# Kernel optimization log

Measured on AMD Instinct MI355X. Metric: run time of the kernel, lower is better.

## Reference

```python
"""One inference step (DEPTH layers) of a hybrid decoder with parallel head groups.

Each layer: RMSNorm -> ONE combined input projection whose columns are split into
  retention group  : q, k, v, output gate g   (RET_HEADS heads of width RET_HD)
  short-conv group : B, C, xt                  (CONV_WIDTH channels, CONV_GROUPS channel groups)
Retention (RetNet, multi-scale per-head decay, rotary xPos-style phases, chunkwise
recurrent form, per-head GroupNorm, swish output gate) and the gated short conv
y = B * conv3(C * xt) run side by side on the same normalised input. Their outputs
are concatenated and mapped by ONE output projection, added to the residual; then
RMSNorm -> SwiGLU FFN -> residual. One final RMSNorm.

Inputs:
  x_prompt   (BATCH, SEQ, D_MODEL)          positions 0..SEQ-1, fresh sequences
  x_sample   (DEC_BATCH, DEC_SEQ, D_MODEL)  positions PAST_LEN..PAST_LEN+DEC_SEQ-1
  state_conv (DEPTH, DEC_BATCH, CONV_K-1, CONV_WIDTH)   last 2 conv-input rows
  state_ret  (DEPTH, DEC_BATCH, RET_HEADS, RET_HD, RET_HD) retention state S
  weights with leading DEPTH axis, plus the final norm gain.
Outputs (tuple):
  y_prompt          (BATCH, SEQ, D_MODEL)
  y_sample          (DEC_BATCH, DEC_SEQ, D_MODEL)
  new_conv_prompt   (DEPTH, BATCH, CONV_K-1, CONV_WIDTH)
  new_ret_prompt    (DEPTH, BATCH, RET_HEADS, RET_HD, RET_HD)
  new_conv_sample   (DEPTH, DEC_BATCH, CONV_K-1, CONV_WIDTH)
  new_ret_sample    (DEPTH, DEC_BATCH, RET_HEADS, RET_HD, RET_HD)
"""
import math
import jax, jax.numpy as jnp
from jax import lax
import numpy as np

D_MODEL = 1024
BATCH = 8
SEQ = 2048
DEPTH = 1
DEC_BATCH = 128
DEC_SEQ = 8
PAST_LEN = 16384

MIX_WIDTH = D_MODEL
RET_WIDTH = MIX_WIDTH // 2
RET_HEADS = 4
RET_HD = RET_WIDTH // RET_HEADS
CONV_WIDTH = MIX_WIDTH - RET_WIDTH
CONV_K = 3
RET_CHUNK = 128
ROPE_BASE = 10000.0
D_FF = ((8 * D_MODEL + 3 * 256 - 1) // (3 * 256)) * 256
IN_COLS = 4 * RET_WIDTH + 3 * CONV_WIDTH
NORM_EPS = 1e-6
GN_EPS = 1e-5


def rmsnorm(x, g):
    x32 = x.astype(jnp.float32)
    y = x32 * lax.rsqrt(jnp.mean(x32 * x32, axis=-1, keepdims=True) + NORM_EPS)
    return (y * g.astype(jnp.float32)).astype(x.dtype)


def rotary(t, pos):
    half = t.shape[-1] // 2
    inv = ROPE_BASE ** (-jnp.arange(half, dtype=jnp.float32) / half)
    ang = pos[:, None] * inv[None, :]
    cos = jnp.cos(ang)[None, :, None, :]
    sin = jnp.sin(ang)[None, :, None, :]
    t32 = t.astype(jnp.float32)
    t1, t2 = t32[..., :half], t32[..., half:]
    return jnp.concatenate([t1 * cos - t2 * sin, t1 * sin + t2 * cos], axis=-1)


def retention_chunkwise(q, k, v, state0):
    """Exact retention S_n = gamma S_{n-1} + k_n^T v_n, o_n = q_n S_n, chunkwise.
    q,k,v: (B, L, H, D) float32; state0: (B, H, D, D) float32."""
    B, L, H, D = q.shape
    C = math.gcd(L, RET_CHUNK)
    n = L // C
    log_g = jnp.log1p(-jnp.exp2(-5.0 - jnp.arange(H, dtype=jnp.float32)))
    idx = jnp.arange(C, dtype=jnp.float32)
    diff = idx[:, None] - idx[None, :]
    causal = diff >= 0
    decay = jnp.where(causal[None], jnp.exp(jnp.where(causal, diff, 0.0)[None] * log_g[:, None, None]), 0.0)
    xi = jnp.exp((idx[None, :] + 1.0) * log_g[:, None])
    zeta = jnp.exp((C - 1.0 - idx[None, :]) * log_g[:, None])
    g_chunk = jnp.exp(C * log_g)

    def to_chunks(t):
        return t.reshape(B, n, C, H, D).transpose(1, 0, 3, 2, 4)

    def step(R, xs):
        qc, kc, vc = xs
        scores = jnp.einsum('bhid,bhjd->bhij', qc, kc) * decay[None]
        o = jnp.einsum('bhij,bhjv->bhiv', scores, vc)
        o = o + jnp.einsum('bhid,bhdv->bhiv', qc, R) * xi[None, :, :, None]
        R_new = R * g_chunk[None, :, None, None] + jnp.einsum(
            'bhjd,bhjv->bhdv', kc * zeta[None, :, :, None], vc)
        return R_new, o

    R_fin, o = lax.scan(step, state0, (to_chunks(q), to_chunks(k), to_chunks(v)))
    o = o.transpose(1, 0, 3, 2, 4).reshape(B, L, H, D)
    return o, R_fin


def layer(x, conv_state, ret_state, pos0, norm1_g, w_in, conv_w, ret_gn_g, w_out,
          norm2_g, w_gate, w_up, w_down):
    B, L, _ = x.shape
    h = rmsnorm(x, norm1_g)
    proj = h @ w_in
    splits = np.cumsum([RET_WIDTH] * 4 + [CONV_WIDTH] * 2).tolist()
    q, k, v, g, bg, cg, xt = jnp.split(proj, splits, axis=-1)

    pos = pos0 + jnp.arange(L, dtype=jnp.float32)
    qh = rotary(q.reshape(B, L, RET_HEADS, RET_HD), pos)
    kh = rotary(k.reshape(B, L, RET_HEADS, RET_HD), pos) * (RET_HD ** -0.5)
    vh = v.reshape(B, L, RET_HEADS, RET_HD).astype(jnp.float32)
    o, R_new = retention_chunkwise(qh, kh, vh, ret_state.astype(jnp.float32))
    mu = jnp.mean(o, axis=-1, keepdims=True)
    var = jnp.mean(jnp.square(o - mu), axis=-1, keepdims=True)
    o = ((o - mu) * lax.rsqrt(var + GN_EPS)).reshape(B, L, RET_WIDTH) * ret_gn_g.astype(jnp.float32)
    o_ret = (jax.nn.silu(g.astype(jnp.float32)) * o).astype(x.dtype)

    u = cg * xt
    ext = jnp.concatenate([conv_state.astype(u.dtype), u], axis=1)
    conv_y = sum(conv_w[j] * ext[:, j:j + L] for j in range(CONV_K))
    conv_new = ext[:, L:]
    o_conv = bg * conv_y

    x = x + jnp.concatenate([o_ret, o_conv.astype(x.dtype)], axis=-1) @ w_out

    h2 = rmsnorm(x, norm2_g)
    x = x + (jax.nn.silu(h2 @ w_gate) * (h2 @ w_up)) @ w_down
    return x, conv_new, R_new


def setup_inputs(seed: int = 0) -> dict:
    key = jax.random.key(seed)
    ks = jax.random.split(key, 16)
    f32 = jnp.float32
    nrm = lambda k, s, sc: jax.random.normal(k, s, f32) * sc
    return {
        "x_prompt": nrm(ks[0], (BATCH, SEQ, D_MODEL), 1.0),
        "x_sample": nrm(ks[1], (DEC_BATCH, DEC_SEQ, D_MODEL), 1.0),
        "state_conv": nrm(ks[2], (DEPTH, DEC_BATCH, CONV_K - 1, CONV_WIDTH), 1.0),
        "state_ret": nrm(ks[3], (DEPTH, DEC_BATCH, RET_HEADS, RET_HD, RET_HD), 0.5),
        "norm1_g": 1.0 + nrm(ks[4], (DEPTH, D_MODEL), 0.01),
        "w_in": nrm(ks[5], (DEPTH, D_MODEL, IN_COLS), D_MODEL ** -0.5),
        "conv_w": nrm(ks[6], (DEPTH, CONV_K, CONV_WIDTH), 0.5),
        "ret_gn_g": 1.0 + nrm(ks[7], (DEPTH, RET_WIDTH), 0.01),
        "w_out": nrm(ks[8], (DEPTH, MIX_WIDTH, D_MODEL), MIX_WIDTH ** -0.5),
        "norm2_g": 1.0 + nrm(ks[9], (DEPTH, D_MODEL), 0.01),
        "w_gate": nrm(ks[10], (DEPTH, D_MODEL, D_FF), D_MODEL ** -0.5),
        "w_up": nrm(ks[11], (DEPTH, D_MODEL, D_FF), D_MODEL ** -0.5),
        "w_down": nrm(ks[12], (DEPTH, D_FF, D_MODEL), D_FF ** -0.5),
        "norm_f_g": 1.0 + nrm(ks[13], (D_MODEL,), 0.01),
    }


def reference(x_prompt, x_sample, state_conv, state_ret, norm1_g, w_in, conv_w, ret_gn_g,
              w_out, norm2_g, w_gate, w_up, w_down, norm_f_g):
    hp, hs = x_prompt, x_sample
    cp_list, rp_list, cs_list, rs_list = [], [], [], []
    for l in range(DEPTH):
        params = (norm1_g[l], w_in[l], conv_w[l], ret_gn_g[l], w_out[l],
                  norm2_g[l], w_gate[l], w_up[l], w_down[l])
        conv0 = jnp.zeros((BATCH, CONV_K - 1, CONV_WIDTH), x_prompt.dtype)
        ret0 = jnp.zeros((BATCH, RET_HEADS, RET_HD, RET_HD), jnp.float32)
        hp, cp, rp = layer(hp, conv0, ret0, 0.0, *params)
        hs, cs, rs = layer(hs, state_conv[l], state_ret[l], float(PAST_LEN), *params)
        cp_list.append(cp); rp_list.append(rp); cs_list.append(cs); rs_list.append(rs)
    y_prompt = rmsnorm(hp, norm_f_g)
    y_sample = rmsnorm(hs, norm_f_g)
    new_conv_prompt = jnp.stack(cp_list)
    new_ret_prompt = jnp.stack(rp_list)
    new_conv_sample = jnp.stack(cs_list)
    new_ret_sample = jnp.stack(rs_list)
    return (y_prompt, y_sample, new_conv_prompt, new_ret_prompt, new_conv_sample, new_ret_sample)
```

## Files before the change

### kernel.hip

```cpp
#include <hip/hip_runtime.h>
#include <hip/hip_cooperative_groups.h>
#include <cstdio>
#include <cstdint>
namespace cg = cooperative_groups;
#define MK_N_LAUNCHES 1
namespace pg8 {
#define PG8_LAS __attribute__((address_space(3)))
typedef unsigned short bf16_t;
typedef short bf16x8 __attribute__((ext_vector_type(8)));
typedef float f32x4 __attribute__((ext_vector_type(4)));
typedef unsigned u32x4 __attribute__((ext_vector_type(4)));
constexpr int BM = 256, BK = 64, HALF = 128, HTB = HALF * BK * 2  , STAGE_BYTES = 8 * HTB, NXCD = 8, WGM = 8;

__host__ __device__ __forceinline__ int lds_byte(int r, int c) { const int st = (r >> 4) * 2 + (c >> 5), rr = r & 15, cc = c & 31, ob = rr * 64 + cc * 2; return st * 1024 + (ob ^ (((ob >> 9) & 1) << 5)); }
__host__ __device__ __forceinline__ void stage_rc(int b, int& R, int& C) { const int st = b / 1024, sb = b % 1024, swz = sb ^ (((sb >> 9) & 1) << 5); R = (st >> 1) * 16 + swz / 64; C = (st & 1) * 32 + (swz % 64) / 2; }
__host__ __device__ __forceinline__ int perm32(int rho) { const int n = rho >> 4, i = rho & 15; return 8 * (i >> 2) + 4 * n + (i & 3); }

struct Unit { int pm, pn; };
struct Gemm { const bf16_t* A; const bf16_t* Bt; int M, N, K; };

struct StaticOrder {
    int nM, nN, nwg, G, c;
    __host__ __device__ void init(int M, int N, int G_, int c_) { nM = M / BM; nN = N / BM; nwg = nM * nN; G = G_; c = c_; }
    __host__ __device__ bool next(int i, Unit& u) const {
// ... 96 lines not shown
            PG8_WAIT_V(6); PG8_BAR; PG8_MMA(1, 1, At, B1); PG8_BAR;
            }
        }
        if constexpr (ALIGN_EPI) { if (wr == 0) PG8_BAR; }
        if constexpr (!Epi::AFTER_DRAIN) { E(acc, cur, wr, wc, fr, fq); S.done(cur); }
        if (!has_next) break;
#pragma unroll
        for (int a = 0; a < 2; ++a)
#pragma unroll
            for (int b = 0; b < 2; ++b)
#pragma unroll
                for (int m = 0; m < 4; ++m)
#pragma unroll
                    for (int n = 0; n < 2; ++n) acc[a][b][m][n] = (f32x4){0.f, 0.f, 0.f, 0.f};
        cur = nxt; cA = nA; cB = nB; ++ui;
        if constexpr (ALIGN_EPI) { if (wr == 1) PG8_BAR; }
    }
    PG8_WAIT_V(0);
    if constexpr (!ALIGN_EPI) { if (wr == 0) PG8_BAR; }
    PG8_BAR;
    if constexpr (Epi::AFTER_DRAIN) { E.fused(acc, cur, wr, wc, fr, fq, lds, wid, lane); S.done(cur); }
#undef PG8_SA
#undef PG8_SB
#undef PG8_STAGE
#undef PG8_LDA
#undef PG8_LDB
#undef PG8_MMA
#undef PG8_WAIT_V
#undef PG8_WAIT_L
#undef PG8_BAR
#undef PG8_SCHED
}
}

#ifndef MK_N_LAUNCHES
#define MK_N_LAUNCHES 1
#endif
constexpr int DM = 1024, NPROMPT = 16384, M = 17408, SEQ = 2048;
constexpr int NIN = 3584, PROJW = 3072, FF = 2816, NGU = 5632;
constexpr int NPHASE = 9;
constexpr int NWAVES = 8;
constexpr size_t MiB = 1u << 20;
constexpr size_t WS_WIN = 0, WS_WOUT = 7 * MiB, WS_WGU = 9 * MiB, WS_WDN = 20 * MiB, WS_CS = 26 * MiB, WS_SS2 = 28 * MiB;
constexpr size_t WS_XN = 30 * MiB;
constexpr size_t WS_PROJ = 64 * MiB;
constexpr size_t WS_KV = 166 * MiB;
constexpr size_t WS_RS = 198 * MiB;
constexpr size_t WS_MIX = 214 * MiB;
constexpr size_t WS_END = 248 * MiB;
constexpr int LDS_BYTES = 147456, MISC_OFF = 143360;
constexpr size_t WS_CTL = 29 * MiB + 512 * 1024, CTL_BYTES = 16384;
constexpr size_t OUT_Y = 0, OUT_NCP = (size_t)M * DM, OUT_NRP = OUT_NCP + 8192, OUT_NCS = OUT_NRP + 524288, OUT_NRS = OUT_NCS + 131072;

#define GAS __attribute__((address_space(1)))
#define LAS __attribute__((address_space(3)))
typedef unsigned short bf16;
typedef unsigned v4u __attribute__((ext_vector_type(4)));
typedef unsigned v2u __attribute__((ext_vector_type(2)));
typedef float f32x4 __attribute__((ext_vector_type(4)));
typedef short bf16x8 __attribute__((ext_vector_type(8)));
typedef short s16x4 __attribute__((ext_vector_type(4)));
using pg8::cvt_pk_bf16;
#define LDS_WAIT() asm volatile("s_waitcnt lgkmcnt(0)" ::: "memory")

__device__ __forceinline__ float bf2f(unsigned h) { return __builtin_bit_cast(float, h << 16); }
__device__ __forceinline__ float bflo(unsigned w) { return __builtin_bit_cast(float, w << 16); }
__device__ __forceinline__ float bfhi(unsigned w) { return __builtin_bit_cast(float, w & 0xffff0000u); }
__device__ __forceinline__ v4u pack8(f32x4 a, f32x4 b) { v4u w; w.x = cvt_pk_bf16(a[0], a[1]); w.y = cvt_pk_bf16(a[2], a[3]); w.z = cvt_pk_bf16(b[0], b[1]); w.w = cvt_pk_bf16(b[2], b[3]); return w; }
__device__ __forceinline__ void unpack8(v4u w, f32x4& a, f32x4& b) { a = (f32x4){bflo(w.x), bfhi(w.x), bflo(w.y), bfhi(w.y)}; b = (f32x4){bflo(w.z), bfhi(w.z), bflo(w.w), bfhi(w.w)}; }
__device__ __forceinline__ float wave_sum(float v) {
#pragma unroll
    for (int o = 1; o < 64; o <<= 1) v += __shfl_xor(v, o);
    return v;
}
__device__ __forceinline__ float silu_f(float x) { return x * __builtin_amdgcn_rcpf(1.0f + __builtin_amdgcn_exp2f(-1.4426950408889634f * x)); }
__device__ __forceinline__ float log2_gamma(int h) { return log2f(1.0f - exp2f(-5.0f - (float)h)); }

struct EpiInProj {
    static constexpr bool PERM = true, AFTER_DRAIN = false;
    bf16* P; const float* cs;
    __device__ __forceinline__ void operator()(const f32x4 (&acc)[2][2][4][2], const pg8::Unit& u, int wr, int wc, int fr, int fq) const {
        const int pn = u.pn, cgp = wc * 32 + 8 * fq, rowb = u.pm * 256 + wr * 64 + fr;
        if (pn < 4) {
            const int sec = pn >> 1, head = 2 * (pn & 1) + (cgp >> 6), dd = cgp & 63;
            const float sc = sec ? 0.08838834764831845f : 1.0f;
            const int oc = sec * 512 + head * 128 + dd;
#pragma unroll
            for (int ai = 0; ai < 2; ++ai)
#pragma unroll
                for (int m = 0; m < 4; ++m) {
                    const int row = rowb + ai * 128 + m * 16;
                    const int pidx = row < NPROMPT ? (row & (SEQ - 1)) : SEQ + (row & 7);
                    const float* t = cs + (size_t)pidx * 128 + dd;
                    const f32x4 c0 = *(const f32x4*)t, c1 = *(const f32x4*)(t + 4), s0 = *(const f32x4*)(t + 64), s1 = *(const f32x4*)(t + 68);
                    const f32x4 a0 = acc[ai][0][m][0], a1 = acc[ai][0][m][1], b0 = acc[ai][1][m][0], b1 = acc[ai][1][m][1];
                    bf16* o = P + (size_t)row * PROJW + oc;
                    *(v4u*)o = pack8((a0 * c0 - b0 * s0) * sc, (a1 * c1 - b1 * s1) * sc);
                    *(v4u*)(o + 64) = pack8((a0 * s0 + b0 * c0) * sc, (a1 * s1 + b1 * c1) * sc);
                }
        } else if (pn < 10) {
#pragma unroll
            for (int ai = 0; ai < 2; ++ai)
#pragma unroll
                for (int m = 0; m < 4; ++m) {
                    const int row = rowb + ai * 128 + m * 16;
                    bf16* o = P + (size_t)row * PROJW + pn * 256 + cgp;
                    *(v4u*)o = pack8(acc[ai][0][m][0], acc[ai][0][m][1]);
                    *(v4u*)(o + 128) = pack8(acc[ai][1][m][0], acc[ai][1][m][1]);
                }
        } else {
#pragma unroll
            for (int ai = 0; ai < 2; ++ai)
#pragma unroll
                for (int m = 0; m < 4; ++m) {
                    const int row = rowb + ai * 128 + m * 16;
                    bf16* o = P + (size_t)row * PROJW + 2560 + (pn - 10) * 128 + cgp;
                    *(v4u*)o = pack8(acc[ai][0][m][0] * acc[ai][1][m][0], acc[ai][0][m][1] * acc[ai][1][m][1]);
                }
        }
    }
};
struct EpiOut {
    static constexpr bool PERM = true, AFTER_DRAIN = false;
    const float* xp; const float* xs; float* x1; bf16* h2; const float* g2; float* ss2;
    __device__ __forceinline__ void operator()(const f32x4 (&acc)[2][2][4][2], const pg8::Unit& u, int wr, int wc, int fr, int fq) const {
        const int cgp = wc * 32 + 8 * fq, rowb = u.pm * 256 + wr * 64 + fr;
#pragma unroll
        for (int ai = 0; ai < 2; ++ai)
#pragma unroll
            for (int m = 0; m < 4; ++m) {
                const int row = rowb + ai * 128 + m * 16;
                const float* xr = row < NPROMPT ? xp + (size_t)row * DM : xs + (size_t)(row - NPROMPT) * DM;
                float ss = 0.f;
#pragma unroll
                for (int bj = 0; bj < 2; ++bj) {
                    const int col = u.pn * 256 + bj * 128 + cgp;
                    const f32x4 v0 = acc[ai][bj][m][0] + *(const f32x4*)(xr + col), v1 = acc[ai][bj][m][1] + *(const f32x4*)(xr + col + 4);
                    float* o = x1 + (size_t)row * DM + col;
                    *(f32x4*)o = v0; *(f32x4*)(o + 4) = v1;
                    ss += (v0[0] * v0[0] + v0[1] * v0[1]) + (v0[2] * v0[2] + v0[3] * v0[3]) + (v1[0] * v1[0] + v1[1] * v1[1]) + (v1[2] * v1[2] + v1[3] * v1[3]);
                    const f32x4 g0 = *(const f32x4*)(g2 + col), g1 = *(const f32x4*)(g2 + col + 4);
                    *(v4u*)(h2 + (size_t)row * DM + col) = pack8(v0 * g0, v1 * g1);
                }
                ss += __shfl_xor(ss, 16); ss += __shfl_xor(ss, 32);
                if (fq == 0) ss2[(size_t)row * 16 + u.pn * 4 + wc] = ss;
            }
    }
};
struct EpiGU {
    static constexpr bool PERM = true, AFTER_DRAIN = false;
    const float* ss2; bf16* act;
    __device__ __forceinline__ void operator()(const f32x4 (&acc)[2][2][4][2], const pg8::Unit& u, int wr, int wc, int fr, int fq) const {
        const int cgp = wc * 32 + 8 * fq, rowb = u.pm * 256 + wr * 64 + fr;
#pragma unroll
        for (int ai = 0; ai < 2; ++ai)
#pragma unroll
            for (int m = 0; m < 4; ++m) {
                const int row = rowb + ai * 128 + m * 16;
                const f32x4* sp = (const f32x4*)(ss2 + (size_t)row * 16);
                const f32x4 p0 = sp[0], p1 = sp[1], p2 = sp[2], p3 = sp[3];
                const f32x4 ps = (p0 + p1) + (p2 + p3);
                const float r = rsqrtf(((ps[0] + ps[1]) + (ps[2] + ps[3])) * (1.0f / DM) + 1e-6f);
                f32x4 o[2];
#pragma unroll
                for (int n = 0; n < 2; ++n) {
                    const f32x4 g = acc[ai][0][m][n] * r, up = acc[ai][1][m][n] * r;
                    o[n] = (f32x4){silu_f(g[0]) * up[0], silu_f(g[1]) * up[1], silu_f(g[2]) * up[2], silu_f(g[3]) * up[3]};
                }
                *(v4u*)(act + (size_t)row * FF + u.pn * 128 + cgp) = pack8(o[0], o[1]);
// ... 14 lines not shown
                for (int bj = 0; bj < 2; ++bj) {
                    float* o = io + (size_t)row * DM + u.pn * 256 + bj * 128 + cgp;
                    const f32x4 v0 = acc[ai][bj][m][0] + *(const f32x4*)o, v1 = acc[ai][bj][m][1] + *(const f32x4*)(o + 4);
                    *(f32x4*)o = v0; *(f32x4*)(o + 4) = v1;
                }
            }
    }
};

__device__ __forceinline__ unsigned off_b(unsigned row, unsigned ch) { return 256u * row + 16u * (ch ^ (((row & 3u) << 2) | ((row >> 2) & 3u))); }
__device__ __forceinline__ unsigned row_addr16(unsigned lane, unsigned rb, unsigned s) { return off_b((lane & 15u) + 16u * rb, 4u * s + (lane >> 4)); }
__device__ __forceinline__ unsigned tr_addr16(unsigned lane, unsigned c, unsigned ks, unsigned t) {
    const unsigned g = lane >> 4, q = (lane & 15u) >> 2, p = lane & 3u;
    return off_b(32u * ks + 8u * g + 4u * t + q, 2u * c + (p >> 1)) + 8u * (p & 1u);
}
__device__ __forceinline__ void tr_frags4(unsigned img, unsigned lane, unsigned c, bf16x8 (&f)[4]) {
    const unsigned a0 = img + tr_addr16(lane, c, 0, 0), a1 = img + tr_addr16(lane, c, 0, 1);
    s16x4 r0, r1, r2, r3, r4, r5, r6, r7;
    asm volatile("ds_read_b64_tr_b16 %0, %8\n\t"
                 "ds_read_b64_tr_b16 %1, %9\n\t"
                 "ds_read_b64_tr_b16 %2, %8 offset:8192\n\t"
                 "ds_read_b64_tr_b16 %3, %9 offset:8192\n\t"
                 "ds_read_b64_tr_b16 %4, %8 offset:16384\n\t"
                 "ds_read_b64_tr_b16 %5, %9 offset:16384\n\t"
                 "ds_read_b64_tr_b16 %6, %8 offset:24576\n\t"
                 "ds_read_b64_tr_b16 %7, %9 offset:24576\n\t"
                 "s_waitcnt lgkmcnt(0)"
                 : "=&v"(r0), "=&v"(r1), "=&v"(r2), "=&v"(r3), "=&v"(r4), "=&v"(r5), "=&v"(r6), "=&v"(r7)
                 : "v"(a0), "v"(a1) : "memory");
    f[0] = (bf16x8){r0[0], r0[1], r0[2], r0[3], r1[0], r1[1], r1[2], r1[3]};
    f[1] = (bf16x8){r2[0], r2[1], r2[2], r2[3], r3[0], r3[1], r3[2], r3[3]};
    f[2] = (bf16x8){r4[0], r4[1], r4[2], r4[3], r5[0], r5[1], r5[2], r5[3]};
    f[3] = (bf16x8){r6[0], r6[1], r6[2], r6[3], r7[0], r7[1], r7[2], r7[3]};
}
#define MFMA16(a, b, c) __builtin_amdgcn_mfma_f32_16x16x32_bf16((a), (b), (c), 0, 0, 0)

template <bool SCALE>
__device__ __forceinline__ void stage_tile(LAS unsigned char* img, const bf16* src, size_t pitch, int tid, float zl) {
    v4u v[4];
#pragma unroll
    for (int k = 0; k < 4; ++k) { const int id = tid + 512 * k, row = id >> 4, ch = id & 15; v[k] = *(const v4u*)(src + (size_t)row * pitch + ch * 8); }
#pragma unroll
    for (int k = 0; k < 4; ++k) { const int id = tid + 512 * k, row = id >> 4, ch = id & 15;
        v4u w = v[k];
        if (SCALE) { f32x4 a, b; unpack8(w, a, b); const float z = __builtin_amdgcn_exp2f((float)(127 - row) * zl); w = pack8(a * z, b * z); }
        *(LAS v4u*)(img + off_b(row, ch)) = w; }
}

__device__ __forceinline__ void kv_unit(LAS unsigned char* lds, const bf16* proj, float* kv, int unit, int tid) {
    const int b = unit >> 6, h = (unit >> 4) & 3, c = unit & 15, row0 = b * SEQ + c * 128;
    const int lane = tid & 63, w = __builtin_amdgcn_readfirstlane(tid >> 6), fr = lane & 15, fq = lane >> 4;
    const float l2g = log2_gamma(h);
    LAS unsigned char* Kimg = lds; LAS unsigned char* Vimg = lds + 32768;
    stage_tile<true>(Kimg, proj + (size_t)row0 * PROJW + 512 + h * 128, PROJW, tid, l2g);
    stage_tile<false>(Vimg, proj + (size_t)row0 * PROJW + 1024 + h * 128, PROJW, tid, 0.f);
    __syncthreads();
    bf16x8 aK[4]; tr_frags4((unsigned)(size_t)Kimg, lane, w, aK);
    float* o = kv + (size_t)unit * 16384 + (size_t)(16 * w + 4 * fq) * 128 + fr;
#pragma unroll
    for (int nb = 0; nb < 8; ++nb) {
        bf16x8 bV[4]; tr_frags4((unsigned)(size_t)Vimg, lane, nb, bV);
        f32x4 acc = {0.f, 0.f, 0.f, 0.f};
#pragma unroll
        for (int s = 0; s < 4; ++s) acc = MFMA16(aK[s], bV[s], acc);
#pragma unroll
        for (int e = 0; e < 4; ++e) o[e * 128 + nb * 16] = acc[e];
    }
    __syncthreads();
}

__device__ __forceinline__ void sample_unit(LAS unsigned char* lds, const bf16* proj, const float* state_ret, const float* gn_g, bf16* mix, float* new_ret, int unit, int tid) {
    const int b = unit >> 2, h = unit & 3, row0 = NPROMPT + b * 8;
    const int lane = tid & 63, w = __builtin_amdgcn_readfirstlane(tid >> 6);
    LAS float* qT = (LAS float*)lds;
    LAS float* kzT = qT + 1024;
    LAS float* kT = kzT + 1024;
    LAS float* vs = kT + 1024;
    LAS float* sc = vs + 1024;
    LAS float* po = sc + 64;
    const float l2g = log2_gamma(h);
#pragma unroll
    for (int k2 = 0; k2 < 2; ++k2) {
        const int e = tid + 512 * k2, i = e >> 7, d = e & 127;
        const bf16* base = proj + (size_t)(row0 + i) * PROJW + h * 128 + d;
        const float q = bf2f(base[0]), k = bf2f(base[512]), v = bf2f(base[1024]);
        qT[d * 8 + i] = q; kT[d * 8 + i] = k; kzT[d * 8 + i] = k * __builtin_amdgcn_exp2f((float)(7 - i) * l2g); vs[i * 128 + d] = v;
    }
    __syncthreads();
    if (tid < 64) {
        const int i = tid >> 3, j = tid & 7; float s = 0.f;
        for (int d = 0; d < 128; ++d) s += qT[d * 8 + i] * kT[d * 8 + j];
        sc[i * 8 + j] = (j <= i) ? s * __builtin_amdgcn_exp2f((float)(i - j) * l2g) : 0.f;
    }
    const int v4 = (tid & 31) * 4, dg = tid >> 5;
    f32x4 vv[8], pacc[8];
#pragma unroll
    for (int j = 0; j < 8; ++j) { vv[j] = *(const LAS f32x4*)(vs + j * 128 + v4); pacc[j] = (f32x4){0.f, 0.f, 0.f, 0.f}; }
    const float g8 = __builtin_amdgcn_exp2f(8.0f * l2g);
    const float* Rin = state_ret + (size_t)(b * 4 + h) * 16384 + v4;
    float* Rout = new_ret + (size_t)(b * 4 + h) * 16384 + v4;
    f32x4 rr[8];
#pragma unroll
    for (int dd = 0; dd < 8; ++dd) rr[dd] = *(const f32x4*)(Rin + (size_t)(dg * 8 + dd) * 128);
#pragma unroll
    for (int dd = 0; dd < 8; ++dd) {
        const int d = dg * 8 + dd; const f32x4 r = rr[dd];
        const f32x4 q0 = *(const LAS f32x4*)(qT + d * 8), q1 = *(const LAS f32x4*)(qT + d * 8 + 4);
        const f32x4 z0 = *(const LAS f32x4*)(kzT + d * 8), z1 = *(const LAS f32x4*)(kzT + d * 8 + 4);
        f32x4 rn = r * g8;
#pragma unroll
        for (int i = 0; i < 4; ++i) { pacc[i] += r * q0[i]; pacc[4 + i] += r * q1[i]; rn += vv[i] * z0[i]; rn += vv[4 + i] * z1[i]; }
        *(f32x4*)(Rout + (size_t)d * 128) = rn;
    }
#pragma unroll
    for (int i = 0; i < 8; ++i) {
#pragma unroll
        for (int k = 0; k < 4; ++k) pacc[i][k] += __shfl_xor(pacc[i][k], 32);
        if (lane < 32) *(LAS f32x4*)(po + (w * 8 + i) * 128 + v4) = pacc[i];
    }
    __syncthreads();
    {
        const int i = w, v = lane * 2;
        float o0 = 0.f, o1 = 0.f;
#pragma unroll
        for (int ww = 0; ww < 8; ++ww) { o0 += po[(ww * 8 + i) * 128 + v]; o1 += po[(ww * 8 + i) * 128 + v + 1]; }
        const float xi = __builtin_amdgcn_exp2f((float)(i + 1) * l2g);
        o0 *= xi; o1 *= xi;
#pragma unroll
        for (int j = 0; j < 8; ++j) { const float s = sc[i * 8 + j]; o0 += s * vs[j * 128 + v]; o1 += s * vs[j * 128 + v + 1]; }
        const float mean = wave_sum(o0 + o1) * (1.0f / 128.0f);
        const float d0 = o0 - mean, d1 = o1 - mean;
        const float var = wave_sum(d0 * d0 + d1 * d1) * (1.0f / 128.0f);
        const float rstd = rsqrtf(var + 1e-5f);
        const unsigned gw = *(const unsigned*)(proj + (size_t)(row0 + i) * PROJW + 1536 + h * 128 + v);
        const float y0 = silu_f(bflo(gw)) * (d0 * rstd * gn_g[h * 128 + v]), y1 = silu_f(bfhi(gw)) * (d1 * rstd * gn_g[h * 128 + v + 1]);
        *(unsigned*)(mix + (size_t)(row0 + i) * DM + h * 128 + v) = cvt_pk_bf16(y0, y1);
    }
    __syncthreads();
}

__device__ __forceinline__ void conv_unit(const bf16* proj, const float* state_conv, const float* conv_w, bf16* mix, float* ncp, float* ncs, int unit, int tid) {
    const int cgp = (tid & 63) * 8, w = tid >> 6;
    const f32x4 w0a = *(const f32x4*)(conv_w + cgp), w0b = *(const f32x4*)(conv_w + cgp + 4);
    const f32x4 w1a = *(const f32x4*)(conv_w + 512 + cgp), w1b = *(const f32x4*)(conv_w + 512 + cgp + 4);
    const f32x4 w2a = *(const f32x4*)(conv_w + 1024 + cgp), w2b = *(const f32x4*)(conv_w + 1024 + cgp + 4);
#pragma unroll
    for (int rr = 0; rr < 4; ++rr) {
        const int m = unit * 32 + w + 8 * rr;
        const bool samp = m >= NPROMPT;
        const int l = samp ? (m & 7) : (m & (SEQ - 1)), bb = samp ? ((m - NPROMPT) >> 3) : (m >> 11);
        const bf16* pr = proj + (size_t)m * PROJW + cgp;
        f32x4 u2a, u2b, ga, gb, u1a, u1b, u0a, u0b;
        unpack8(*(const v4u*)(pr + 2560), u2a, u2b);
        unpack8(*(const v4u*)(pr + 2048), ga, gb);
        const f32x4 zero = {0.f, 0.f, 0.f, 0.f};
        if (l >= 1) unpack8(*(const v4u*)(pr + 2560 - PROJW), u1a, u1b);
        else if (samp) { const float* s = state_conv + (size_t)(bb * 2 + 1) * 512 + cgp; u1a = *(const f32x4*)s; u1b = *(const f32x4*)(s + 4); }
        else { u1a = zero; u1b = zero; }
        if (l >= 2) unpack8(*(const v4u*)(pr + 2560 - 2 * PROJW), u0a, u0b);
        else if (samp) { const float* s = state_conv + (size_t)(bb * 2 + l) * 512 + cgp; u0a = *(const f32x4*)s; u0b = *(const f32x4*)(s + 4); }
        else { u0a = zero; u0b = zero; }
        const f32x4 ya = w0a * u0a + w1a * u1a + w2a * u2a, yb = w0b * u0b + w1b * u1b + w2b * u2b;
        *(v4u*)(mix + (size_t)m * DM + 512 + cgp) = pack8(ga * ya, gb * yb);
        const int L = samp ? 8 : SEQ;
        if (l >= L - 2) { float* d = (samp ? ncs : ncp) + (size_t)(bb * 2 + (l - (L - 2))) * 512 + cgp; *(f32x4*)d = u2a; *(f32x4*)(d + 4) = u2b; }
    }
}

__device__ __forceinline__ unsigned tr_addr16p(unsigned lane, unsigned c, unsigned t) {
    const unsigned g = lane >> 4, q = (lane & 15u) >> 2, p = lane & 3u;
    return off_b(16u * t + 4u * g + q, 2u * c + (p >> 1)) + 8u * (p & 1u);
}
__device__ __forceinline__ void tr_frags4p(unsigned img, unsigned lane, unsigned c, bf16x8 (&f)[4]) {
    const unsigned a0 = img + tr_addr16p(lane, c, 0), a1 = img + tr_addr16p(lane, c, 1);
    s16x4 r0, r1, r2, r3, r4, r5, r6, r7;
    asm volatile("ds_read_b64_tr_b16 %0, %8\n\t"
                 "ds_read_b64_tr_b16 %1, %9\n\t"
                 "ds_read_b64_tr_b16 %2, %8 offset:8192\n\t"
                 "ds_read_b64_tr_b16 %3, %9 offset:8192\n\t"
                 "ds_read_b64_tr_b16 %4, %8 offset:16384\n\t"
                 "ds_read_b64_tr_b16 %5, %9 offset:16384\n\t"
                 "ds_read_b64_tr_b16 %6, %8 offset:24576\n\t"
                 "ds_read_b64_tr_b16 %7, %9 offset:24576\n\t"
                 "s_waitcnt lgkmcnt(0)"
                 : "=&v"(r0), "=&v"(r1), "=&v"(r2), "=&v"(r3), "=&v"(r4), "=&v"(r5), "=&v"(r6), "=&v"(r7)
                 : "v"(a0), "v"(a1) : "memory");
    f[0] = (bf16x8){r0[0], r0[1], r0[2], r0[3], r1[0], r1[1], r1[2], r1[3]};
    f[1] = (bf16x8){r2[0], r2[1], r2[2], r2[3], r3[0], r3[1], r3[2], r3[3]};
    f[2] = (bf16x8){r4[0], r4[1], r4[2], r4[3], r5[0], r5[1], r5[2], r5[3]};
    f[3] = (bf16x8){r6[0], r6[1], r6[2], r6[3], r7[0], r7[1], r7[2], r7[3]};
}
__device__ __forceinline__ void ro_phase(LAS unsigned char* lds, const bf16* proj, const bf16* rs, const float* gn_g, bf16* mix, int bx, int G, int tid) {
    const int lane = tid & 63, w = __builtin_amdgcn_readfirstlane(tid >> 6), fr = lane & 15, fq = lane >> 4;
    LAS unsigned char* Kimg = lds; LAS unsigned char* Vimg = lds + 32768; LAS unsigned char* Rimg = lds + 65536; LAS unsigned char* Stg = lds + 98304 + w * 4096;
    v4u pk[4], pv[4], pr[4]; bf16x8 pq[4];
#define RO_LOAD(unit) do { const int b_ = (unit) >> 6, h_ = ((unit) >> 4) & 3, c_ = (unit) & 15, row0_ = b_ * SEQ + c_ * 128; const bf16* pb_ = proj + (size_t)row0_ * PROJW + h_ * 128; \
        _Pragma("unroll") for (int k = 0; k < 4; ++k) { const int id = tid + 512 * k, row = id >> 4, ch = id & 15; const bf16* p_ = pb_ + (size_t)row * PROJW + ch * 8; \
            pk[k] = *(const v4u*)(p_ + 512); pv[k] = *(const v4u*)(p_ + 1024); pr[k] = *(const v4u*)(rs + (size_t)(unit) * 16384 + row * 128 + ch * 8); } \
        _Pragma("unroll") for (int s = 0; s < 4; ++s) pq[s] = *(const bf16x8*)(pb_ + (size_t)(16 * w + fr) * PROJW + 32 * s + 8 * fq); } while (0)
    int it = bx;
    if (it < 512) RO_LOAD(it);
    const int tid_o = tid, lane_o = lane;
    for (; it < 512; it += G) {
        int tid = tid_o, lane = lane_o;
        asm volatile("" : "+v"(tid), "+v"(lane));
        const int fr = lane & 15, fq = lane >> 4;
        const int b = it >> 6, h = (it >> 4) & 3, c = it & 15, row0 = b * SEQ + c * 128;
        const float l2g = log2_gamma(h);
#pragma unroll
        for (int k = 0; k < 4; ++k) { const int id = tid + 512 * k, row = id >> 4, ch = id & 15; const unsigned o = off_b(row, ch);
            *(LAS v4u*)(Kimg + o) = pk[k]; *(LAS v4u*)(Vimg + o) = pv[k]; *(LAS v4u*)(Rimg + o) = pr[k]; }
        bf16x8 aQ[4]; v4u gv[4];
#pragma unroll
        for (int s = 0; s < 4; ++s) aQ[s] = pq[s];
#pragma unroll
        for (int k = 0; k < 4; ++k) { const int id = lane + 64 * k, r = id >> 4, ch = id & 15; gv[k] = *(const v4u*)(proj + (size_t)(row0 + 16 * w + r) * PROJW + 1536 + h * 128 + ch * 8); }
        float gg[8];
#pragma unroll
        for (int nb = 0; nb < 8; ++nb) gg[nb] = gn_g[h * 128 + nb * 16 + fr];
        __syncthreads();
        f32x4 accO[8];
        f32x4 xi4;
#pragma unroll
        for (int e = 0; e < 4; ++e) xi4[e] = __builtin_amdgcn_exp2f((float)(16 * w + 4 * fq + e + 1) * l2g);
#pragma unroll
        for (int nb = 0; nb < 8; ++nb) {
            bf16x8 bR[4]; tr_frags4((unsigned)(size_t)Rimg, lane, nb, bR);
            f32x4 a = {0.f, 0.f, 0.f, 0.f};
#pragma unroll
            for (int s = 0; s < 4; ++s) a = MFMA16(aQ[s], bR[s], a);
            accO[nb] = a * xi4;
        }
        const int il = 16 * w + fr;
        bf16x8 aP[4];
#pragma unroll
        for (int s = 0; s < 4; ++s) {
            v4u pw = {0u, 0u, 0u, 0u};
#pragma unroll
            for (int hf = 0; hf < 2; ++hf) {
                const int jb = 2 * s + hf;
                if (jb <= w) {
                    f32x4 a = {0.f, 0.f, 0.f, 0.f};
#pragma unroll
                    for (int s2 = 0; s2 < 4; ++s2) { const bf16x8 kf = *(const LAS bf16x8*)(Kimg + row_addr16(lane, jb, s2)); a = MFMA16(kf, aQ[s2], a); }
                    float p[4];
#pragma unroll
                    for (int e = 0; e < 4; ++e) { const int dlt = il - (16 * jb + 4 * fq + e); p[e] = dlt >= 0 ? a[e] * __builtin_amdgcn_exp2f((float)dlt * l2g) : 0.f; }
                    if (hf == 0) { pw.x = cvt_pk_bf16(p[0], p[1]); pw.y = cvt_pk_bf16(p[2], p[3]); } else { pw.z = cvt_pk_bf16(p[0], p[1]); pw.w = cvt_pk_bf16(p[2], p[3]); }
                }
            }
            aP[s] = __builtin_bit_cast(bf16x8, pw);
        }
        __builtin_amdgcn_sched_barrier(0);
        if (it + G < 512) RO_LOAD(it + G);
        __builtin_amdgcn_sched_barrier(0);
#pragma unroll
        for (int nb = 0; nb < 8; ++nb) {
            bf16x8 bV[4]; tr_frags4p((unsigned)(size_t)Vimg, lane, nb, bV);
            f32x4 a = accO[nb];
#pragma unroll
            for (int s = 0; s < 4; ++s) if (2 * s <= w) a = MFMA16(aP[s], bV[s], a);
            accO[nb] = a;
        }
#pragma unroll
        for (int e = 0; e < 4; ++e) {
            float o[8], sm = 0.f;
#pragma unroll
            for (int nb = 0; nb < 8; ++nb) { o[nb] = accO[nb][e]; sm += o[nb]; }
            sm += __shfl_xor(sm, 1); sm += __shfl_xor(sm, 2); sm += __shfl_xor(sm, 4); sm += __shfl_xor(sm, 8);
// ... 190 lines not shown
    float* CS = (float*)(ws + WS_CS); float* SS2 = (float*)(ws + WS_SS2);
    bf16* XN = (bf16*)(ws + WS_XN); bf16* PROJ = (bf16*)(ws + WS_PROJ); bf16* ACT = (bf16*)(ws + WS_PROJ);
    float* KV = (float*)(ws + WS_KV); bf16* RS = (bf16*)(ws + WS_RS); bf16* MIX = (bf16*)(ws + WS_MIX);
#define IN(k) (lo <= (k) && (k) < hi)
    XcdBarrier bar; bar.bar = (unsigned*)(ws + WS_CTL); bar.x = 0; bar.st = nullptr;
    if (hi - lo > 1) {
        volatile LAS unsigned* misc = (volatile LAS unsigned*)(lds + MISC_OFF);
        if (tid < 32) misc[tid] = 0u;
        __syncthreads();
        bar = xcd_barrier_post((unsigned*)(ws + WS_CTL), misc + 8);
    }
#define SEAM(k) do { if (IN(k) && IN((k) + 1)) { xcd_barrier(bar); } } while (0)

    if (IN(0)) {
        LAS float* scr = (LAS float*)(lds + wave * 16384);
        const int gw = bx * NWAVES + wave, NGW = G * NWAVES;
        constexpr int I_IN = 16 * (NIN / 32), I_OUT = 16 * 32, I_G = 16 * (FF / 32), I_DN = (FF / 64) * 32;
        constexpr int NITEMS = I_IN + I_OUT + 2 * I_G + I_DN;
        for (int it = gw; it < NITEMS; it += NGW) {
            int r = it;
            if (r < I_IN) { const int kb = r / (NIN / 32), nb = r % (NIN / 32); p0_transpose_item(w_in, DM, NIN, Wt_in, 64 * kb, 32 * nb, win_dst(32 * nb), scr, lane); continue; } r -= I_IN;
            if (r < I_OUT) { const int kb = r / 32, nb = r % 32; p0_transpose_item(w_out, DM, DM, Wt_out, 64 * kb, 32 * nb, 32 * nb, scr, lane); continue; } r -= I_OUT;
            if (r < I_G) { const int kb = r / (FF / 32), nb = r % (FF / 32), s = 32 * nb; p0_transpose_item(w_gate, DM, FF, Wt_gu, 64 * kb, s, (s >> 7) * 256 + (s & 127), scr, lane); continue; } r -= I_G;
            if (r < I_G) { const int kb = r / (FF / 32), nb = r % (FF / 32), s = 32 * nb; p0_transpose_item(w_up, DM, FF, Wt_gu, 64 * kb, s, (s >> 7) * 256 + 128 + (s & 127), scr, lane); continue; } r -= I_G;
            { const int kb = r / 32, nb = r % 32; p0_transpose_item(w_down, FF, DM, Wt_dn, 64 * kb, 32 * nb, 32 * nb, scr, lane); }
        }
        for (int m = gw; m < M; m += NGW) {
            const float* xrow = m < NPROMPT ? x_prompt + (size_t)m * DM : x_sample + (size_t)(m - NPROMPT) * DM;
            const f32x4* xr = (const f32x4*)xrow + lane; f32x4 v[4]; float s = 0.f;
#pragma unroll
            for (int j = 0; j < 4; ++j) { v[j] = xr[64 * j]; s += (v[j][0] * v[j][0] + v[j][1] * v[j][1]) + (v[j][2] * v[j][2] + v[j][3] * v[j][3]); }
            const float r = rsqrtf(wave_sum(s) * (1.0f / DM) + 1e-6f);
            v2u* o8 = (v2u*)(XN + (size_t)m * DM) + lane;
#pragma unroll
            for (int j = 0; j < 4; ++j) { const f32x4 g = ((const f32x4*)norm1_g)[lane + 64 * j]; const f32x4 y = v[j] * r * g; v2u wv; wv.x = cvt_pk_bf16(y[0], y[1]); wv.y = cvt_pk_bf16(y[2], y[3]); o8[64 * j] = wv; }
        }
        for (int e = bx * 512 + tid; e < (SEQ + 8) * 64; e += G * 512) {
            const int p = e >> 6, i = e & 63;
            const double pos = p < SEQ ? (double)p : (double)(16384 + (p - SEQ));
            const double inv = exp2(-(double)i * (13.287712379549449 / 64.0));
            const double rev = pos * inv * 0.15915494309189535;
            const float fr_ = (float)(rev - floor(rev));
            CS[(size_t)p * 128 + i] = __builtin_amdgcn_cosf(fr_); CS[(size_t)p * 128 + 64 + i] = __builtin_amdgcn_sinf(fr_);
        }
    }
    SEAM(0);
    if (IN(1)) {
        pg8::Gemm g{XN, Wt_in, M, NIN, DM}; pg8::StaticOrder S; S.init(M, NIN, G, bx);
        EpiInProj E{PROJ, CS};
        pg8::gemm_phase<EpiInProj, pg8::StaticOrder, true, true>(lds, g, S, E);
    }
    SEAM(1);
    if (IN(2)) {
        for (int it = bx; it < 512; it += G) kv_unit(lds, PROJ, KV, it, tid);
        for (int it = bx; it < 512; it += G) sample_unit(lds, PROJ, state_ret, ret_gn_g, MIX, out + OUT_NRS, it, tid);
        for (int it = bx; it < M / 32; it += G) conv_unit(PROJ, state_conv, conv_w, MIX, out + OUT_NCP, out + OUT_NCS, it, tid);
    }
    SEAM(2);
    if (IN(3)) {
        for (int e4 = bx * 512 + tid; e4 < 32 * 4096; e4 += G * 512) {
            const int bh = e4 >> 12, dv = (e4 & 4095) * 4, h = bh & 3;
            const float g128 = __builtin_amdgcn_exp2f(128.0f * log2_gamma(h));
            const float* kvp = KV + (size_t)bh * 16 * 16384 + dv; bf16* rp = RS + (size_t)bh * 16 * 16384 + dv;
            f32x4 kvv[16];
#pragma unroll
            for (int c = 0; c < 16; ++c) kvv[c] = *(const f32x4*)(kvp + (size_t)c * 16384);
            f32x4 r = {0.f, 0.f, 0.f, 0.f};
#pragma unroll
            for (int c = 0; c < 16; ++c) { v2u wv; wv.x = cvt_pk_bf16(r[0], r[1]); wv.y = cvt_pk_bf16(r[2], r[3]); *(v2u*)(rp + (size_t)c * 16384) = wv; r = r * g128 + kvv[c]; }
            *(f32x4*)(out + OUT_NRP + (size_t)bh * 16384 + dv) = r;
        }
    }
    SEAM(3);
    if (IN(4)) {
        ro_phase(lds, PROJ, RS, ret_gn_g, MIX, bx, G, tid);
    }
    SEAM(4);
    if (IN(5)) {
        pg8::Gemm g{MIX, Wt_out, NPROMPT, DM, DM}; pg8::StaticOrder S; S.init(NPROMPT, DM, G, bx);
        EpiOut E{x_prompt, x_sample, out + OUT_Y, XN, norm2_g, SS2};
        pg8::gemm_phase<EpiOut, pg8::StaticOrder, true, true>(lds, g, S, E);
        for (int it = bx; it < 256; it += G) small_gemm_unit<0>(lds, MIX, Wt_out, DM, NPROMPT + (it >> 3) * 32, (it & 7) * 128, x_sample, out + OUT_Y, XN, norm2_g, SS2, tid);
    }
    SEAM(5);
    if (IN(6)) {
        pg8::Gemm g{XN, Wt_gu, M, NGU, DM}; pg8::StaticOrder S; S.init(M, NGU, G, bx);
        EpiGU E{SS2, ACT};
        pg8::gemm_phase<EpiGU, pg8::StaticOrder, true, true>(lds, g, S, E);
    }
    SEAM(6);
    if (IN(7)) {
        pg8::Gemm g{ACT, Wt_dn, NPROMPT, DM, FF}; pg8::StaticOrder S; S.init(NPROMPT, DM, G, bx);
        EpiDown E{out + OUT_Y};
        pg8::gemm_phase<EpiDown, pg8::StaticOrder, true, true>(lds, g, S, E);
        for (int it = bx; it < 256; it += G) small_gemm_unit<1>(lds, ACT, Wt_dn, FF, NPROMPT + (it >> 3) * 32, (it & 7) * 128, nullptr, out + OUT_Y, nullptr, nullptr, nullptr, tid);
    }
    SEAM(7);
    if (IN(8)) {
        const int gw = bx * NWAVES + wave, NGW = G * NWAVES;
        for (int m = gw; m < M; m += NGW) {
            f32x4* xr = (f32x4*)(out + OUT_Y + (size_t)m * DM) + lane; f32x4 v[4]; float s = 0.f;
#pragma unroll
            for (int j = 0; j < 4; ++j) { v[j] = xr[64 * j]; s += (v[j][0] * v[j][0] + v[j][1] * v[j][1]) + (v[j][2] * v[j][2] + v[j][3] * v[j][3]); }
            const float r = rsqrtf(wave_sum(s) * (1.0f / DM) + 1e-6f);
#pragma unroll
            for (int j = 0; j < 4; ++j) { const f32x4 g = ((const f32x4*)norm_f_g)[lane + 64 * j]; xr[64 * j] = v[j] * r * g; }
        }
    }
#undef IN
#undef SEAM
}

extern "C" void kernel_launch(void* const* d_in, const int* in_sizes, int n_in, void* d_out, int out_size, void* d_ws, size_t ws_size, hipStream_t stream) {
    static int grid = 0;
    if (grid == 0) {
        if (n_in != 14 || ws_size < WS_END) { fprintf(stderr, "kernel_launch: unexpected n_in %d / ws_size %zu\n", n_in, ws_size); grid = -1; return; }
        int dev = 0, cus = 0, per_cu = 0;
        if (hipGetDevice(&dev) != hipSuccess || hipDeviceGetAttribute(&cus, hipDeviceAttributeMultiprocessorCount, dev) != hipSuccess) { grid = -1; return; }
        if (hipFuncSetAttribute((const void*)mk_fwd, hipFuncAttributeMaxDynamicSharedMemorySize, LDS_BYTES) != hipSuccess) { fprintf(stderr, "kernel_launch: hipFuncSetAttribute failed\n"); grid = -1; return; }
        if (hipOccupancyMaxActiveBlocksPerMultiprocessor(&per_cu, (const void*)mk_fwd, NWAVES * 64, LDS_BYTES) != hipSuccess || per_cu < 1) { fprintf(stderr, "kernel_launch: occupancy query gave %d\n", per_cu); (void)hipGetLastError(); per_cu = 1; }
        grid = cus * per_cu;
    }
    if (grid < 0) return;
    if (hipMemsetAsync((char*)d_ws + WS_CTL, 0, CTL_BYTES, stream) != hipSuccess) { fprintf(stderr, "kernel_launch: memset failed\n"); return; }
    Args a{};
    for (int i = 0; i < 14; ++i) a.in[i] = (const float*)d_in[i];
    a.out = (float*)d_out; a.ws = (unsigned char*)d_ws;
#if MK_N_LAUNCHES == 1
// ... 17 lines not shown
```

Measured before the change: 655.9 us.

## Store projection outputs in head-major contiguous layout for retention phases

The in-projection epilogue now writes q, k, v and gate into separate head-major buffers, one 128-wide contiguous row per token per head, and puts the conv B/C/xt channels in their own 1024-wide buffer. The kv, sample, conv and retention-output phases read from these buffers, so a chunk's K/V/Q/gate tiles become contiguous 32 KB blocks instead of strided 256-byte rows at a 3072-element pitch. The goal is more coalesced, cache-friendly loads in the memory-bound retention phases. The epilogue's writes become more scattered in exchange. Optional compile-time repeat macros are also added for timing individual phases; they are off by default.

```diff
diff --git a/kernel.hip b/kernel.hip
--- a/kernel.hip
+++ b/kernel.hip
@@ -172,6 +172,12 @@
 constexpr size_t WS_CTL = 29 * MiB + 512 * 1024, CTL_BYTES = 16384;
 constexpr size_t OUT_Y = 0, OUT_NCP = (size_t)M * DM, OUT_NRP = OUT_NCP + 8192, OUT_NCS = OUT_NRP + 524288, OUT_NRS = OUT_NCS + 131072;
 
+constexpr size_t KS = (size_t)M * 512;
+constexpr int BUW = 1024;
+__device__ __forceinline__ size_t tokoff(int row, int head) {
+    if (row < NPROMPT) return ((size_t)(((row >> 11) * 4 + head) * SEQ + (row & (SEQ - 1)))) * 128;
+    const int ms = row - NPROMPT; return (size_t)NPROMPT * 512 + ((size_t)((((ms >> 3) * 4 + head) * 8) + (ms & 7))) * 128;
+}
 #define GAS __attribute__((address_space(1)))
 #define LAS __attribute__((address_space(3)))
 typedef unsigned short bf16;
@@ -204,7 +210,6 @@
         if (pn < 4) {
             const int sec = pn >> 1, head = 2 * (pn & 1) + (cgp >> 6), dd = cgp & 63;
             const float sc = sec ? 0.08838834764831845f : 1.0f;
-            const int oc = sec * 512 + head * 128 + dd;
 #pragma unroll
             for (int ai = 0; ai < 2; ++ai)
 #pragma unroll
@@ -214,17 +219,28 @@
                     const float* t = cs + (size_t)pidx * 128 + dd;
                     const f32x4 c0 = *(const f32x4*)t, c1 = *(const f32x4*)(t + 4), s0 = *(const f32x4*)(t + 64), s1 = *(const f32x4*)(t + 68);
                     const f32x4 a0 = acc[ai][0][m][0], a1 = acc[ai][0][m][1], b0 = acc[ai][1][m][0], b1 = acc[ai][1][m][1];
-                    bf16* o = P + (size_t)row * PROJW + oc;
+                    bf16* o = P + (size_t)sec * KS + tokoff(row, head) + dd;
                     *(v4u*)o = pack8((a0 * c0 - b0 * s0) * sc, (a1 * c1 - b1 * s1) * sc);
                     *(v4u*)(o + 64) = pack8((a0 * s0 + b0 * c0) * sc, (a1 * s1 + b1 * c1) * sc);
                 }
-        } else if (pn < 10) {
+        } else if (pn < 8) {
+            const int kind = 2 + ((pn - 4) >> 1), h0 = (pn & 1) * 2;
 #pragma unroll
             for (int ai = 0; ai < 2; ++ai)
 #pragma unroll
                 for (int m = 0; m < 4; ++m) {
                     const int row = rowb + ai * 128 + m * 16;
-                    bf16* o = P + (size_t)row * PROJW + pn * 256 + cgp;
+                    bf16* o = P + (size_t)kind * KS + tokoff(row, h0) + cgp;
+                    *(v4u*)o = pack8(acc[ai][0][m][0], acc[ai][0][m][1]);
+                    *(v4u*)(o + (tokoff(row, h0 + 1) - tokoff(row, h0))) = pack8(acc[ai][1][m][0], acc[ai][1][m][1]);
+                }
+        } else if (pn < 10) {
+#pragma unroll
+            for (int ai = 0; ai < 2; ++ai)
+#pragma unroll
+                for (int m = 0; m < 4; ++m) {
+                    const int row = rowb + ai * 128 + m * 16;
+                    bf16* o = P + 4 * KS + (size_t)row * BUW + (pn - 8) * 256 + cgp;
                     *(v4u*)o = pack8(acc[ai][0][m][0], acc[ai][0][m][1]);
                     *(v4u*)(o + 128) = pack8(acc[ai][1][m][0], acc[ai][1][m][1]);
                 }
@@ -234,7 +250,7 @@
 #pragma unroll
                 for (int m = 0; m < 4; ++m) {
                     const int row = rowb + ai * 128 + m * 16;
-                    bf16* o = P + (size_t)row * PROJW + 2560 + (pn - 10) * 128 + cgp;
+                    bf16* o = P + 4 * KS + (size_t)row * BUW + 512 + (pn - 10) * 128 + cgp;
                     *(v4u*)o = pack8(acc[ai][0][m][0] * acc[ai][1][m][0], acc[ai][0][m][1] * acc[ai][1][m][1]);
                 }
         }
@@ -355,8 +371,9 @@
     const int lane = tid & 63, w = __builtin_amdgcn_readfirstlane(tid >> 6), fr = lane & 15, fq = lane >> 4;
     const float l2g = log2_gamma(h);
     LAS unsigned char* Kimg = lds; LAS unsigned char* Vimg = lds + 32768;
-    stage_tile<true>(Kimg, proj + (size_t)row0 * PROJW + 512 + h * 128, PROJW, tid, l2g);
-    stage_tile<false>(Vimg, proj + (size_t)row0 * PROJW + 1024 + h * 128, PROJW, tid, 0.f);
+    const size_t tb = ((size_t)((b * 4 + h) * SEQ + c * 128)) * 128;
+    stage_tile<true>(Kimg, proj + KS + tb, 128, tid, l2g);
+    stage_tile<false>(Vimg, proj + 2 * KS + tb, 128, tid, 0.f);
     __syncthreads();
     bf16x8 aK[4]; tr_frags4((unsigned)(size_t)Kimg, lane, w, aK);
     float* o = kv + (size_t)unit * 16384 + (size_t)(16 * w + 4 * fq) * 128 + fr;
@@ -385,8 +402,8 @@
 #pragma unroll
     for (int k2 = 0; k2 < 2; ++k2) {
         const int e = tid + 512 * k2, i = e >> 7, d = e & 127;
-        const bf16* base = proj + (size_t)(row0 + i) * PROJW + h * 128 + d;
-        const float q = bf2f(base[0]), k = bf2f(base[512]), v = bf2f(base[1024]);
+        const bf16* base = proj + tokoff(row0 + i, h) + d;
+        const float q = bf2f(base[0]), k = bf2f(base[KS]), v = bf2f(base[2 * KS]);
         qT[d * 8 + i] = q; kT[d * 8 + i] = k; kzT[d * 8 + i] = k * __builtin_amdgcn_exp2f((float)(7 - i) * l2g); vs[i * 128 + d] = v;
     }
     __syncthreads();
@@ -435,7 +452,7 @@
         const float d0 = o0 - mean, d1 = o1 - mean;
         const float var = wave_sum(d0 * d0 + d1 * d1) * (1.0f / 128.0f);
         const float rstd = rsqrtf(var + 1e-5f);
-        const unsigned gw = *(const unsigned*)(proj + (size_t)(row0 + i) * PROJW + 1536 + h * 128 + v);
+        const unsigned gw = *(const unsigned*)(proj + 3 * KS + tokoff(row0 + i, h) + v);
         const float y0 = silu_f(bflo(gw)) * (d0 * rstd * gn_g[h * 128 + v]), y1 = silu_f(bfhi(gw)) * (d1 * rstd * gn_g[h * 128 + v + 1]);
         *(unsigned*)(mix + (size_t)(row0 + i) * DM + h * 128 + v) = cvt_pk_bf16(y0, y1);
     }
@@ -452,15 +469,15 @@
         const int m = unit * 32 + w + 8 * rr;
         const bool samp = m >= NPROMPT;
         const int l = samp ? (m & 7) : (m & (SEQ - 1)), bb = samp ? ((m - NPROMPT) >> 3) : (m >> 11);
-        const bf16* pr = proj + (size_t)m * PROJW + cgp;
+        const bf16* pr = proj + 4 * KS + (size_t)m * BUW + cgp;
         f32x4 u2a, u2b, ga, gb, u1a, u1b, u0a, u0b;
-        unpack8(*(const v4u*)(pr + 2560), u2a, u2b);
-        unpack8(*(const v4u*)(pr + 2048), ga, gb);
+        unpack8(*(const v4u*)(pr + 512), u2a, u2b);
+        unpack8(*(const v4u*)(pr), ga, gb);
         const f32x4 zero = {0.f, 0.f, 0.f, 0.f};
-        if (l >= 1) unpack8(*(const v4u*)(pr + 2560 - PROJW), u1a, u1b);
+        if (l >= 1) unpack8(*(const v4u*)(pr + 512 - BUW), u1a, u1b);
         else if (samp) { const float* s = state_conv + (size_t)(bb * 2 + 1) * 512 + cgp; u1a = *(const f32x4*)s; u1b = *(const f32x4*)(s + 4); }
         else { u1a = zero; u1b = zero; }
-        if (l >= 2) unpack8(*(const v4u*)(pr + 2560 - 2 * PROJW), u0a, u0b);
+        if (l >= 2) unpack8(*(const v4u*)(pr + 512 - 2 * BUW), u0a, u0b);
         else if (samp) { const float* s = state_conv + (size_t)(bb * 2 + l) * 512 + cgp; u0a = *(const f32x4*)s; u0b = *(const f32x4*)(s + 4); }
         else { u0a = zero; u0b = zero; }
         const f32x4 ya = w0a * u0a + w1a * u1a + w2a * u2a, yb = w0b * u0b + w1b * u1b + w2b * u2b;
@@ -497,10 +514,10 @@
     const int lane = tid & 63, w = __builtin_amdgcn_readfirstlane(tid >> 6), fr = lane & 15, fq = lane >> 4;
     LAS unsigned char* Kimg = lds; LAS unsigned char* Vimg = lds + 32768; LAS unsigned char* Rimg = lds + 65536; LAS unsigned char* Stg = lds + 98304 + w * 4096;
     v4u pk[4], pv[4], pr[4]; bf16x8 pq[4];
-#define RO_LOAD(unit) do { const int b_ = (unit) >> 6, h_ = ((unit) >> 4) & 3, c_ = (unit) & 15, row0_ = b_ * SEQ + c_ * 128; const bf16* pb_ = proj + (size_t)row0_ * PROJW + h_ * 128; \
-        _Pragma("unroll") for (int k = 0; k < 4; ++k) { const int id = tid + 512 * k, row = id >> 4, ch = id & 15; const bf16* p_ = pb_ + (size_t)row * PROJW + ch * 8; \
-            pk[k] = *(const v4u*)(p_ + 512); pv[k] = *(const v4u*)(p_ + 1024); pr[k] = *(const v4u*)(rs + (size_t)(unit) * 16384 + row * 128 + ch * 8); } \
-        _Pragma("unroll") for (int s = 0; s < 4; ++s) pq[s] = *(const bf16x8*)(pb_ + (size_t)(16 * w + fr) * PROJW + 32 * s + 8 * fq); } while (0)
+#define RO_LOAD(unit) do { const int b_ = (unit) >> 6, h_ = ((unit) >> 4) & 3, c_ = (unit) & 15; const bf16* pb_ = proj + ((size_t)((b_ * 4 + h_) * SEQ + c_ * 128)) * 128; \
+        _Pragma("unroll") for (int k = 0; k < 4; ++k) { const int id = tid + 512 * k; const bf16* p_ = pb_ + id * 8; \
+            pk[k] = *(const v4u*)(p_ + KS); pv[k] = *(const v4u*)(p_ + 2 * KS); pr[k] = *(const v4u*)(rs + (size_t)(unit) * 16384 + id * 8); } \
+        _Pragma("unroll") for (int s = 0; s < 4; ++s) pq[s] = *(const bf16x8*)(pb_ + (size_t)(16 * w + fr) * 128 + 32 * s + 8 * fq); } while (0)
     int it = bx;
     if (it < 512) RO_LOAD(it);
     const int tid_o = tid, lane_o = lane;
@@ -517,7 +534,7 @@
 #pragma unroll
         for (int s = 0; s < 4; ++s) aQ[s] = pq[s];
 #pragma unroll
-        for (int k = 0; k < 4; ++k) { const int id = lane + 64 * k, r = id >> 4, ch = id & 15; gv[k] = *(const v4u*)(proj + (size_t)(row0 + 16 * w + r) * PROJW + 1536 + h * 128 + ch * 8); }
+        for (int k = 0; k < 4; ++k) { const int id = lane + 64 * k; gv[k] = *(const v4u*)(proj + 3 * KS + ((size_t)((b * 4 + h) * SEQ + c * 128 + 16 * w)) * 128 + id * 8); }
         float gg[8];
 #pragma unroll
         for (int nb = 0; nb < 8; ++nb) gg[nb] = gn_g[h * 128 + nb * 16 + fr];
@@ -814,9 +831,14 @@
     }
     SEAM(1);
     if (IN(2)) {
-        for (int it = bx; it < 512; it += G) kv_unit(lds, PROJ, KV, it, tid);
-        for (int it = bx; it < 512; it += G) sample_unit(lds, PROJ, state_ret, ret_gn_g, MIX, out + OUT_NRS, it, tid);
-        for (int it = bx; it < M / 32; it += G) conv_unit(PROJ, state_conv, conv_w, MIX, out + OUT_NCP, out + OUT_NCS, it, tid);
+#ifndef MK_REPK
+#define MK_REPK 0
+#define MK_REPS 0
+#define MK_REPC 0
+#endif
+        for (int rep = 0; rep <= MK_REPK; ++rep) for (int it = bx; it < 512; it += G) kv_unit(lds, PROJ, KV, it, tid);
+        for (int rep = 0; rep <= MK_REPS; ++rep) for (int it = bx; it < 512; it += G) sample_unit(lds, PROJ, state_ret, ret_gn_g, MIX, out + OUT_NRS, it, tid);
+        for (int rep = 0; rep <= MK_REPC; ++rep) for (int it = bx; it < M / 32; it += G) conv_unit(PROJ, state_conv, conv_w, MIX, out + OUT_NCP, out + OUT_NCS, it, tid);
     }
     SEAM(2);
     if (IN(3)) {
@@ -836,6 +858,9 @@
     SEAM(3);
     if (IN(4)) {
         ro_phase(lds, PROJ, RS, ret_gn_g, MIX, bx, G, tid);
+#ifdef MK_REP4
+        for (int rep = 0; rep < MK_REP4; ++rep) { xcd_barrier(bar); ro_phase(lds, PROJ, RS, ret_gn_g, MIX, bx, G, tid); }
+#endif
     }
     SEAM(4);
     if (IN(5)) {
```

New measurement: 650.4 us. No clear change (-0.8%).
